# Optimization experiments

Hardware: AMD Instinct MI355X
Metric: run time of the kernel (lower is better)

The kernel has to match this reference:

```python
"""Hybrid decoder block (Griffin-style parallel gated merge of two token mixers).

Per layer:
  h = RMSNorm(x)
  one combined projection h @ w_in -> columns for: DSA attention q/k/v, DSA indexer q/k/weights,
      differential-attention q/k/v, and the two per-branch sigmoid gates
  branch A: DSA sparse attention (indexer I[t,s] = sum_h w[t,h] relu(q_idx[t,h].k_idx[s]),
      causal top-k with k = min(256, L/4), attention over the gathered selected keys)
  branch B: differential attention (softmax(q1 k1) - lambda softmax(q2 k2)) v, headwise RMSNorm
  each branch projected to D_MODEL, merged with per-channel sigmoid gates, one output projection
  x = x + mix ; x = x + SwiGLU(RMSNorm(x)) ; final RMSNorm
Inputs: x (BATCH, SEQ, D_MODEL) float32; positions (BATCH, SEQ) int32; weights stacked on a leading DEPTH axis.
Output: (BATCH, SEQ, D_MODEL).
"""
import math
import jax, jax.numpy as jnp
from jax import lax


D_MODEL = 1024
BATCH = 2
SEQ = 8192
DEPTH = 1

HEAD_DIM = 64
DSA_HEADS = 8
DSA_WIDTH = DSA_HEADS * HEAD_DIM
IDX_HEADS = 8
IDX_DIM = 32
TOPK_MAX = 256
DIFF_HEADS = 4
DIFF_DIM = 64
DIFF_VDIM = 2 * DIFF_DIM
DIFF_QK_WIDTH = DIFF_HEADS * 2 * DIFF_DIM
DIFF_WIDTH = DIFF_HEADS * DIFF_VDIM
DIFF_SUBLN_EPS = 1e-5
N_BRANCH = 2
ROPE_THETA = 500000.0
ROT_FRACTION = 4
ROT_DIM_HEAD = HEAD_DIM // ROT_FRACTION
ROT_DIM_IDX = IDX_DIM // ROT_FRACTION
Q_BLOCK = 128
FFN_MULT = 256
D_FF = -(-8 * D_MODEL // (3 * FFN_MULT)) * FFN_MULT
NORM_EPS = 1e-6

IN_SPLITS = (
    DSA_WIDTH,
    DSA_WIDTH,
    DSA_WIDTH,
    IDX_HEADS * IDX_DIM,
    IDX_DIM,
    IDX_HEADS,
    DIFF_QK_WIDTH,
    DIFF_QK_WIDTH,
    DIFF_WIDTH,
    N_BRANCH * D_MODEL,
)
D_IN = sum(IN_SPLITS)


def rmsnorm(x, g, eps=NORM_EPS):
    xf = x.astype(jnp.float32)
    y = xf * lax.rsqrt(jnp.mean(xf * xf, axis=-1, keepdims=True) + eps)
    return (y * g.astype(jnp.float32)).astype(x.dtype)


def layernorm(x, g, b, eps=NORM_EPS):
    xf = x.astype(jnp.float32)
    mu = jnp.mean(xf, axis=-1, keepdims=True)
    xc = xf - mu
    y = xc * lax.rsqrt(jnp.mean(xc * xc, axis=-1, keepdims=True) + eps)
    return (y * g.astype(jnp.float32) + b.astype(jnp.float32)).astype(x.dtype)


def rope_tables(positions, rot_dim):
    inv_freq = jnp.power(jnp.float32(ROPE_THETA), -jnp.arange(0, rot_dim, 2, dtype=jnp.float32) / rot_dim)
    ang = positions.astype(jnp.float32)[..., None] * inv_freq
    return jnp.cos(ang), jnp.sin(ang)


def apply_partial_rope(x, cos, sin):
    half = cos.shape[-1]
    x1 = x[..., :half]
    x2 = x[..., half:2 * half]
    xp = x[..., 2 * half:]
    c = cos[:, :, None, :].astype(x.dtype)
    s = sin[:, :, None, :].astype(x.dtype)
    return jnp.concatenate([x1 * c - x2 * s, x2 * c + x1 * s, xp], axis=-1)


def split_columns(proj):
    outs = []
    start = 0
    for size in IN_SPLITS:
        outs.append(proj[..., start:start + size])
        start += size
    return outs


def dsa_sparse_attention(q, k, v, q_idx, k_idx, w_idx, n_top):
    B, S = q.shape[0], q.shape[1]
    att_scale = HEAD_DIM ** -0.5
    w_idx = w_idx * (IDX_HEADS ** -0.5 * IDX_DIM ** -0.5)
    s_pos = jnp.arange(S)

    def block(i):
        q0 = i * Q_BLOCK
        qb = lax.dynamic_slice_in_dim(q, q0, Q_BLOCK, axis=1)
        qib = lax.dynamic_slice_in_dim(q_idx, q0, Q_BLOCK, axis=1)
        wib = lax.dynamic_slice_in_dim(w_idx, q0, Q_BLOCK, axis=1)
        t_pos = q0 + jnp.arange(Q_BLOCK)
        causal = s_pos[None, :] <= t_pos[:, None]
        logits = jnp.einsum('bqhd,bsd->bqhs', qib, k_idx)
        score = jnp.einsum('bqhs,bqh->bqs', jax.nn.relu(logits), wib).astype(jnp.float32)
        score = jnp.where(causal[None], score, -jnp.inf)
        _, sel = lax.top_k(score, n_top)
        valid = sel <= t_pos[None, :, None]
        kg = jax.vmap(lambda kb, ib: kb[ib])(k, sel)
        vg = jax.vmap(lambda vb, ib: vb[ib])(v, sel)
        sc = jnp.einsum('bqhd,bqkhd->bhqk', qb, kg).astype(jnp.float32) * att_scale
        sc = jnp.where(valid[:, None], sc, -jnp.inf)
        p = jax.nn.softmax(sc, axis=-1).astype(v.dtype)
        return jnp.einsum('bhqk,bqkhd->bqhd', p, vg)

    out = lax.map(block, jnp.arange(S // Q_BLOCK))
    return jnp.moveaxis(out, 0, 1).reshape(B, S, DSA_WIDTH)


def differential_attention(q, k, v, lam):
    B, S = q.shape[0], q.shape[1]
    scale = DIFF_DIM ** -0.5
    s_pos = jnp.arange(S)

    def block(i):
        q0 = i * Q_BLOCK
        qb = lax.dynamic_slice_in_dim(q, q0, Q_BLOCK, axis=1)
        t_pos = q0 + jnp.arange(Q_BLOCK)
        causal = s_pos[None, :] <= t_pos[:, None]
        sc = jnp.einsum('bqhmd,bshmd->bhmqs', qb, k).astype(jnp.float32) * scale
        sc = jnp.where(causal, sc, -jnp.inf)
        a = jax.nn.softmax(sc, axis=-1)
        a = a[:, :, 0] - lam * a[:, :, 1]
        return jnp.einsum('bhqs,bshe->bqhe', a.astype(v.dtype), v)

    out = lax.map(block, jnp.arange(S // Q_BLOCK))
    return jnp.moveaxis(out, 0, 1).reshape(B, S, DIFF_HEADS, DIFF_VDIM)


def setup_inputs(seed: int = 0) -> dict:
    key = jax.random.key(seed)
    ks = jax.random.split(key, 20)
    f32 = jnp.float32

    def normal(k, shape, std):
        return jax.random.normal(k, shape, dtype=f32) * std

    def gain(k, shape):
        return 1.0 + normal(k, shape, 0.02)

    return {
        'x': normal(ks[0], (BATCH, SEQ, D_MODEL), 1.0),
        'positions': jnp.broadcast_to(jnp.arange(SEQ, dtype=jnp.int32), (BATCH, SEQ)),
        'norm_mix_g': gain(ks[1], (DEPTH, D_MODEL)),
        'w_in': normal(ks[2], (DEPTH, D_MODEL, D_IN), D_MODEL ** -0.5),
        'idx_k_norm_g': gain(ks[3], (DEPTH, IDX_DIM)),
        'idx_k_norm_b': normal(ks[4], (DEPTH, IDX_DIM), 0.02),
        'diff_lambda_q1': normal(ks[5], (DEPTH, DIFF_DIM), 0.1),
        'diff_lambda_k1': normal(ks[6], (DEPTH, DIFF_DIM), 0.1),
        'diff_lambda_q2': normal(ks[7], (DEPTH, DIFF_DIM), 0.1),
        'diff_lambda_k2': normal(ks[8], (DEPTH, DIFF_DIM), 0.1),
        'diff_subln_g': gain(ks[9], (DEPTH, DIFF_VDIM)),
        'gate_b': normal(ks[10], (DEPTH, N_BRANCH * D_MODEL), 0.02),
        'w_branch_dsa': normal(ks[11], (DEPTH, DSA_WIDTH, D_MODEL), DSA_WIDTH ** -0.5),
        'w_branch_diff': normal(ks[12], (DEPTH, DIFF_WIDTH, D_MODEL), DIFF_WIDTH ** -0.5),
        'w_out': normal(ks[13], (DEPTH, D_MODEL, D_MODEL), D_MODEL ** -0.5),
        'norm_ffn_g': gain(ks[14], (DEPTH, D_MODEL)),
        'w_ffn_in': normal(ks[15], (DEPTH, D_MODEL, 2 * D_FF), D_MODEL ** -0.5),
        'w_ffn_out': normal(ks[16], (DEPTH, D_FF, D_MODEL), D_FF ** -0.5),
        'norm_final_g': gain(ks[17], (D_MODEL,)),
    }


def reference(x, positions, norm_mix_g, w_in, idx_k_norm_g, idx_k_norm_b,
              diff_lambda_q1, diff_lambda_k1, diff_lambda_q2, diff_lambda_k2,
              diff_subln_g, gate_b, w_branch_dsa, w_branch_diff, w_out,
              norm_ffn_g, w_ffn_in, w_ffn_out, norm_final_g):
    B, S = x.shape[0], x.shape[1]
    n_top = min(TOPK_MAX, S // 4)
    cos_h, sin_h = rope_tables(positions, ROT_DIM_HEAD)
    cos_i, sin_i = rope_tables(positions, ROT_DIM_IDX)

    for l in range(DEPTH):
        lam_init = 0.8 - 0.6 * math.exp(-0.3 * l)

        h = rmsnorm(x, norm_mix_g[l])
        proj = h @ w_in[l]
        (q_a, k_a, v_a, q_i, k_i, w_i, q_b, k_b, v_b, g) = split_columns(proj)

        q_a = apply_partial_rope(q_a.reshape(B, S, DSA_HEADS, HEAD_DIM), cos_h, sin_h)
        k_a = apply_partial_rope(k_a.reshape(B, S, DSA_HEADS, HEAD_DIM), cos_h, sin_h)
        v_a = v_a.reshape(B, S, DSA_HEADS, HEAD_DIM)
        q_i = apply_partial_rope(q_i.reshape(B, S, IDX_HEADS, IDX_DIM), cos_i, sin_i)
        k_i = layernorm(k_i, idx_k_norm_g[l], idx_k_norm_b[l])
        k_i = apply_partial_rope(k_i[:, :, None, :], cos_i, sin_i)[:, :, 0, :]
        o_a = dsa_sparse_attention(q_a, k_a, v_a, q_i, k_i, w_i, n_top)

        q_b = apply_partial_rope(q_b.reshape(B, S, 2 * DIFF_HEADS, DIFF_DIM), cos_h, sin_h)
        k_b = apply_partial_rope(k_b.reshape(B, S, 2 * DIFF_HEADS, DIFF_DIM), cos_h, sin_h)
        q_b = q_b.reshape(B, S, DIFF_HEADS, 2, DIFF_DIM)
        k_b = k_b.reshape(B, S, DIFF_HEADS, 2, DIFF_DIM)
        v_b = v_b.reshape(B, S, DIFF_HEADS, DIFF_VDIM)
        lam = (jnp.exp(jnp.sum(diff_lambda_q1[l] * diff_lambda_k1[l]).astype(jnp.float32))
               - jnp.exp(jnp.sum(diff_lambda_q2[l] * diff_lambda_k2[l]).astype(jnp.float32))
               + lam_init)
        o_b = differential_attention(q_b, k_b, v_b, lam)
        o_b = rmsnorm(o_b, diff_subln_g[l], eps=DIFF_SUBLN_EPS) * (1.0 - lam_init)
        o_b = o_b.reshape(B, S, DIFF_WIDTH)

        gates = jax.nn.sigmoid(g + gate_b[l]).reshape(B, S, N_BRANCH, D_MODEL)
        merged = (gates[:, :, 0] * (o_a @ w_branch_dsa[l])
                  + gates[:, :, 1] * (o_b @ w_branch_diff[l]))
        x = x + merged @ w_out[l]

        h = rmsnorm(x, norm_ffn_g[l])
        gu = h @ w_ffn_in[l]
        x = x + (jax.nn.silu(gu[..., :D_FF]) * gu[..., D_FF:]) @ w_ffn_out[l]

    return rmsnorm(x, norm_final_g)
```

## Files before the change

### kernel.hip

```cpp
#include <hip/hip_runtime.h>
#include <hip/hip_cooperative_groups.h>
#include <cstdint>
#include <cstdio>

#define DI __device__ __forceinline__
typedef unsigned short bf16_t;
typedef short bf16x8 __attribute__((ext_vector_type(8)));
typedef float f32x16 __attribute__((ext_vector_type(16)));
typedef float f32x4 __attribute__((ext_vector_type(4)));
typedef unsigned u32x4 __attribute__((ext_vector_type(4)));
typedef unsigned long long u64;

constexpr int NB = 2, S = 8192, D = 1024, M = NB * S;
constexpr int NPROJ = 5632, DFF = 2816, NFF1 = 5632;
constexpr float C2 = 0.125f * 1.4426950408889634f;
constexpr float ROPE_THETA = 500000.0f;

constexpr size_t MiB = 1u << 20;
constexpr size_t WS_CTL = 0;
constexpr size_t WS_WT_IN = 1 * MiB, WS_WT_FF1 = 12 * MiB, WS_WT_FF2 = 23 * MiB, WS_WT_OUT = 29 * MiB, WS_WT_DSA = 31 * MiB, WS_WT_DIFF = 32 * MiB;
constexpr size_t WS_ROPE_H = 33 * MiB, WS_ROPE_I = 34 * MiB, WS_ROWSS1 = 34 * MiB + 512 * 1024;
constexpr size_t WS_XN = 36 * MiB, WS_MASK = 36 * MiB, WS_T = 36 * MiB;
constexpr size_t WS_QA = 68 * MiB, WS_KA = 84 * MiB, WS_VA = 100 * MiB, WS_QB = 116 * MiB, WS_KB = 132 * MiB, WS_VB = 148 * MiB;
constexpr size_t WS_QI = 164 * MiB, WS_KI = 172 * MiB, WS_WI = 173 * MiB;
// ... 693 lines not shown
  s16x4 vlo[8],vhi[8]; u32x4 pw0,pw1,pw2,pw3; unsigned long long nw=0ull;
  #define MROT() do{ if(MASKED){ asm volatile("":"+v"(nw)); mlo=(unsigned)nw>>(4*hi); mhi=(unsigned)(nw>>32)>>(4*hi); } }while(0)
  #define PKW(P,B) cvtpk_s(P[B],P[B+1])
  #define PAF(k) __builtin_bit_cast(bf16x8,pw##k)
  #define VFR(i) (bf16x8){vlo[i][0],vlo[i][1],vlo[i][2],vlo[i][3],vhi[i][0],vhi[i][1],vhi[i][2],vhi[i][3]}
  #define PIN(x) asm volatile("":"+v"(x))
  #define MX3(a,b,c) __builtin_fmaxf(__builtin_fmaxf((a),(b)),(c))
  #define GAPA(MF,A0,A1,A2,A3,W0,W1,PW) do{ MF; sacc+=A0; sacc+=A1; sacc+=A2; sacc+=A3; PIN(sacc); W0; W1; PIN(PW); SBAR(); }while(0)
  #define EX(v) __builtin_amdgcn_exp2f(v)
  #define GAPB(MF,X,B,W) do{ MF; X[B]=EX(X[B]); X[B+1]=EX(X[B+1]); X[B+2]=EX(X[B+2]); X[B+3]=EX(X[B+3]); if(MASKED){X[B]=mand(X[B],W,MBIT(B));X[B+1]=mand(X[B+1],W,MBIT(B+1));X[B+2]=mand(X[B+2],W,MBIT(B+2));X[B+3]=mand(X[B+3],W,MBIT(B+3));} PIN(X); SBAR(); }while(0)
  #define VRD(i) do{ vlo[i]=vtr(vp_+(((i)>>2)*4096+((i)&3)*1024)); vhi[i]=vtr(vp_+(((i)>>2)*4096+((i)&3)*1024+512)); }while(0)
  #define KRD(G,j) do{ if(G){ kload2(kf,kp0+sl_next,j); SBAR(); } }while(0)
  #define STEP(C0,C1,P0,P1,t,GK,GV,GL) do{ SBAR(); \
    if(MASKED&&(GV)){ const unsigned vo_=(unsigned)(r32<<10)+8u*(unsigned)((t)+1); asm volatile("global_load_dwordx2 %0, %1, %2":"=&v"(nw):"v"(vo_),"s"(mkw):"memory"); } \
    const lds_cptr vp_=vp0+sl_prev; \
    VRD(0); SBAR(); float sacc=(P0[0]+P0[1]); \
    GAPA(C0=__builtin_amdgcn_mfma_f32_32x32x16_bf16(kf[0],qr[0],negm,0,0,0), P0[2],P0[3],P0[4],P0[5],     pw0[0]=PKW(P0,0), pw0[1]=PKW(P0,2), pw0); \
    VRD(4); SBAR(); GAPA(C1=__builtin_amdgcn_mfma_f32_32x32x16_bf16(kf[1],qr[0],negm,0,0,0), P0[6],P0[7],P0[8],P0[9],     pw0[2]=PKW(P0,4), pw0[3]=PKW(P0,6), pw0); \
    VRD(1); SBAR(); GAPA(C0=__builtin_amdgcn_mfma_f32_32x32x16_bf16(kf[2],qr[1],C0,0,0,0),   P0[10],P0[11],P0[12],P0[13], pw1[0]=PKW(P0,8), pw1[1]=PKW(P0,10), pw1); \
    VRD(5); SBAR(); GAPA(C1=__builtin_amdgcn_mfma_f32_32x32x16_bf16(kf[3],qr[1],C1,0,0,0),   P0[14],P0[15],P1[0],P1[1],   pw1[2]=PKW(P0,12),pw1[3]=PKW(P0,14), pw1); \
    VRD(2); SBAR(); GAPA(C0=__builtin_amdgcn_mfma_f32_32x32x16_bf16(kf[4],qr[2],C0,0,0,0),   P1[2],P1[3],P1[4],P1[5],     pw2[0]=PKW(P1,0), pw2[1]=PKW(P1,2), pw2); \
    VRD(6); SBAR(); GAPA(C1=__builtin_amdgcn_mfma_f32_32x32x16_bf16(kf[5],qr[2],C1,0,0,0),   P1[6],P1[7],P1[8],P1[9],     pw2[2]=PKW(P1,4), pw2[3]=PKW(P1,6), pw2); \
    VRD(3); SBAR(); GAPA(C0=__builtin_amdgcn_mfma_f32_32x32x16_bf16(kf[6],qr[3],C0,0,0,0),   P1[10],P1[11],P1[12],P1[13], pw3[0]=PKW(P1,8), pw3[1]=PKW(P1,10), pw3); \
    VRD(7); SBAR(); GAPA(C1=__builtin_amdgcn_mfma_f32_32x32x16_bf16(kf[7],qr[3],C1,0,0,0),   P1[14],P1[15],0.f,0.f,       pw3[2]=PKW(P1,12),pw3[3]=PKW(P1,14), pw3); \
    l_reg+=sacc; \
    if(GK){DMA_K((t)+3,sl_cur);} if(GV){DMA_V((t)+1,sl_next);} \
    CMASK(C0,C1,t); \
    { float a=MX3(C0[0],C0[1],C1[0]),b=MX3(C0[2],C0[3],C1[1]); a=MX3(a,C1[2],C1[3]); \
      _Pragma("unroll") for(int r=4;r<16;r+=4){a=MX3(a,C0[r],C0[r+1]);b=MX3(b,C0[r+2],C0[r+3]);a=MX3(a,C1[r],C1[r+1]);b=MX3(b,C1[r+2],C1[r+3]);} \
      float rm=__builtin_fmaxf(a,b); { auto rr=__builtin_amdgcn_permlane32_swap(__float_as_uint(rm),__float_as_uint(rm),false,false); rm=__builtin_fmaxf(__uint_as_float(rr[0]),__uint_as_float(rr[1])); } \
      resc=false; \
      if(__builtin_expect(__any(rm>(float)THRL),0)){ const float dl=__builtin_fmaxf(rm,0.f); mhat+=dl; \
        _Pragma("unroll") for(int r=0;r<16;++r){C0[r]-=dl;C1[r]-=dl;} \
        _Pragma("unroll") for(int r=0;r<16;++r)negm[r]=-mhat; asm volatile("":"+v"(negm)); \
        const float f=__builtin_amdgcn_exp2f(-dl); l_reg*=f; if(hi==0)wsf[r32]=f; resc=true; } } \
    SBAR(); \
    GAPB(o[0]=__builtin_amdgcn_mfma_f32_32x32x16_bf16(PAF(0),VFR(0),o[0],0,0,0), C0,0,mlo); \
    GAPB(o[1]=__builtin_amdgcn_mfma_f32_32x32x16_bf16(PAF(0),VFR(4),o[1],0,0,0), C0,4,mlo); \
    KRD(GL,0); GAPB(o[0]=__builtin_amdgcn_mfma_f32_32x32x16_bf16(PAF(1),VFR(1),o[0],0,0,0), C0,8,mlo); \
    KRD(GL,1); GAPB(o[1]=__builtin_amdgcn_mfma_f32_32x32x16_bf16(PAF(1),VFR(5),o[1],0,0,0), C0,12,mlo); \
    KRD(GL,2); GAPB(o[0]=__builtin_amdgcn_mfma_f32_32x32x16_bf16(PAF(2),VFR(2),o[0],0,0,0), C1,0,mhi); \
    KRD(GL,3); GAPB(o[1]=__builtin_amdgcn_mfma_f32_32x32x16_bf16(PAF(2),VFR(6),o[1],0,0,0), C1,4,mhi); \
    GAPB(o[0]=__builtin_amdgcn_mfma_f32_32x32x16_bf16(PAF(3),VFR(3),o[0],0,0,0), C1,8,mhi); \
    GAPB(o[1]=__builtin_amdgcn_mfma_f32_32x32x16_bf16(PAF(3),VFR(7),o[1],0,0,0), C1,12,mhi); \
    }while(0)
  int t=1;
  #undef CMASK
  #define CMASK(P0,P1,t) do{}while(0)
  for(;t+5<NT;t+=2){
    STEP(pB0,pB1,pA0,pA1,t,true,true,true);     WAIT_BAR(2); MROT(); RESC(); ROT();
    STEP(pA0,pA1,pB0,pB1,t+1,true,true,true);   WAIT_BAR(2); MROT(); RESC(); ROT();
  }
  #undef CMASK
  #define CMASK(P0,P1,t) do{ if(!MASKED){ int jb_=(t)-(NT-4); if(jb_>=0)cmask(P0,P1,jb_,qrel,hi);} }while(0)
  #define ENDW(tt) do{ if((tt)+3<NT){WAIT_BAR(2);} else if((tt)+2<NT){WAIT_BAR(1);} else {WAIT_BAR(0);} }while(0)
  for(;t+1<NT;t+=2){
    STEP(pB0,pB1,pA0,pA1,t,(t+3<NT),(t+1<NT),(t+1<NT));       ENDW(t);   MROT(); RESC(); ROT();
    STEP(pA0,pA1,pB0,pB1,t+1,(t+4<NT),(t+2<NT),(t+2<NT));     ENDW(t+1); MROT(); RESC(); ROT();
  }
  STEP(pB0,pB1,pA0,pA1,NT-1,false,false,false); RESC();
  { float sacc=pB0[0]+pB0[1]; _Pragma("unroll") for(int r=2;r<16;++r)sacc+=pB0[r]; _Pragma("unroll") for(int r=0;r<16;++r)sacc+=pB1[r]; l_reg+=sacc;
    pw0=(u32x4){PKW(pB0,0),PKW(pB0,2),PKW(pB0,4),PKW(pB0,6)};pw1=(u32x4){PKW(pB0,8),PKW(pB0,10),PKW(pB0,12),PKW(pB0,14)};pw2=(u32x4){PKW(pB1,0),PKW(pB1,2),PKW(pB1,4),PKW(pB1,6)};pw3=(u32x4){PKW(pB1,8),PKW(pB1,10),PKW(pB1,12),PKW(pB1,14)};
    SBAR(); pv(o,vb0+sl_cur,PAF(0),PAF(1),PAF(2),PAF(3)); }
  #undef PKW
  #undef PAF
  #undef VFR
  #undef PIN
  #undef MX3
  #undef GAPA
  #undef GAPB
  #undef EX
  #undef VRD
  #undef KRD
  #undef STEP
  #undef ENDW
  #undef MROT
  {auto rr=__builtin_amdgcn_permlane32_swap(__float_as_uint(l_reg),__float_as_uint(l_reg),false,false);l_reg=__uint_as_float(rr[0])+__uint_as_float(rr[1]);}
  if(hi==0)wsf[32+r32]=l_reg;asm volatile("s_waitcnt lgkmcnt(0)":::"memory");
  float rli[16];
  #pragma unroll
  for(int r=0;r<16;++r)rli[r]=__builtin_amdgcn_rcpf(wsf[32+crow(r,hi)]);
  bf16*Ow=O+(rowbase+q0+wid*QBLK)*OP;
  { bf16*stg=(bf16*)(shm+LDS_OST)+wid*2048;
    #pragma unroll
    for(int r=0;r<16;++r){const int orow=crow(r,hi);
      #pragma unroll
      for(int d0=0;d0<2;++d0)stg[orow*64+d0*32+r32]=__float2bfloat16(o[d0][r]*rli[r]);}
    asm volatile("s_waitcnt lgkmcnt(0)":::"memory");
    #pragma unroll
    for(int i=0;i<4;++i){const int row=i*8+(lane>>3),ch=lane&7; const u32x4 v=*(const u32x4*)(stg+row*64+ch*8); ATTN_STORE16(Ow+(long)row*OP+ch*8,v);} }
  asm volatile("s_waitcnt lgkmcnt(0)\n\ts_barrier":::"memory");
  #undef DMA_K
  #undef DMA_V
  #undef CMASK
  #undef START
  #undef RESC
  #undef ROT
}
constexpr int ATTN_LDS_BYTES=LDS_BYTES;
#undef SBAR
#undef WAIT_BAR
}
constexpr int IX_SLOT = 8288;
constexpr int IX_BINS = 384;
constexpr int IX_HC_OFF = 4 * IX_SLOT * 4;
constexpr int IX_HC_ROW = 2048, IX_CAP = 256;
constexpr int IX_MB_OFF = IX_HC_OFF + 8 * IX_HC_ROW;
constexpr int IX_CNT_OFF = IX_MB_OFF + 8 * 128 * 8;
constexpr int IX_MM_OFF = IX_CNT_OFF + 32;
constexpr int IX_LDS = IX_MM_OFF + 64;
DI int ix_bin(float x, float lo, float scale) { const int b = (int)((x - lo) * scale); return b > IX_BINS - 1 ? IX_BINS - 1 : b; }
DI float fkey_inv(unsigned k) { return __uint_as_float((k & 0x80000000u) ? (k & 0x7fffffffu) : ~k); }

DI void index_phase(unsigned char* ws, char* ldsc, int G, int bx, const int wid_s, const int sub) {
    const int lane = lane_id_asm(), wid = wid_s, r32 = lane & 31, hi = lane >> 5;
    float* sc = (float*)ldsc;
    char* hcA = ldsc + IX_HC_OFF;
    unsigned* mb32 = (unsigned*)(ldsc + IX_MB_OFF);
    unsigned* cntA = (unsigned*)(ldsc + IX_CNT_OFF);
    unsigned* mmA = (unsigned*)(ldsc + IX_MM_OFF);
    const bf16_t* QI = (const bf16_t*)(ws + WS_QI); const bf16_t* KI = (const bf16_t*)(ws + WS_KI); const float* WI = (const float*)(ws + WS_WI);
    u64* MASK = (u64*)(ws + WS_MASK);
    for (int i = lane; i < IX_BINS; i += 64) ((unsigned*)(hcA + wid * IX_HC_ROW))[i] = 0u;
    for (int i = lane; i < 256; i += 64) mb32[wid * 256 + i] = 0u;
    if (lane == 0) { cntA[wid] = 0u; mmA[2 * wid] = 0xFFFFFFFFu; mmA[2 * wid + 1] = 0u; }
    __syncthreads();
    for (int item = bx; item < 2048; item += G) {
        const int b = item >> 10, j = item & 1023, gA = 2047 - j, gB = j, rowbase = b * S;
        const int nA = 4 * gA + 4, nB = 4 * gB + 4, offB = (nA + 63) & ~63;
        {
            bf16x8 qa0, qa1, qb0, qb1; float wa[16], wb[16];
            { const int row = r32 & 3, head = r32 >> 2;
              const bf16_t* pa = QI + (size_t)(rowbase + 4 * gA + row) * 256 + head * 32 + 8 * hi; qa0 = *(const bf16x8*)pa; qa1 = *(const bf16x8*)(pa + 16);
              const bf16_t* pb = QI + (size_t)(rowbase + 4 * gB + row) * 256 + head * 32 + 8 * hi; qb0 = *(const bf16x8*)pb; qb1 = *(const bf16x8*)(pb + 16); }
#pragma unroll
            for (int jj = 0; jj < 4; ++jj)
#pragma unroll
                for (int row = 0; row < 4; ++row) {
                    wa[4 * jj + row] = WI[(size_t)(rowbase + 4 * gA + row) * 8 + 2 * jj + hi];
                    wb[4 * jj + row] = WI[(size_t)(rowbase + 4 * gB + row) * 8 + 2 * jj + hi];
                }
            const int ntAr = (nA + 31) >> 5, ntB = (nB + 31) >> 5;
            const f32x16 zero = {};
            float mnA0 = INFINITY, mnA1 = INFINITY, mxA0 = -INFINITY, mxA1 = -INFINITY, mnB0 = INFINITY, mnB1 = INFINITY, mxB0 = -INFINITY, mxB1 = -INFINITY;
            const bf16_t* kp = KI + (size_t)(rowbase + 32 * wid + r32) * 32 + 8 * hi;
            bf16x8 k0 = *(const bf16x8*)kp, k1 = *(const bf16x8*)(kp + 16);
            for (int k = wid; k < ntAr; k += 8) {
                const bf16x8 c0 = k0, c1 = k1;
                kp += 8 * 32 * 32;
                if (k + 8 < ntAr) { k0 = *(const bf16x8*)kp; k1 = *(const bf16x8*)(kp + 16); }
                const int key = 32 * k + r32;
                {
                    f32x16 acc = MFMA32(qa0, c0, zero); acc = MFMA32(qa1, c1, acc);
                    float s[4];
#pragma unroll
                    for (int row = 0; row < 4; ++row) {
                        float t = wa[row] * fmaxf(acc[row], 0.f);
                        t += wa[4 + row] * fmaxf(acc[4 + row], 0.f); t += wa[8 + row] * fmaxf(acc[8 + row], 0.f); t += wa[12 + row] * fmaxf(acc[12 + row], 0.f);
                        const auto rr = __builtin_amdgcn_permlane32_swap(__float_as_uint(t), __float_as_uint(t), false, false);
                        s[row] = (__uint_as_float(rr[0]) + __uint_as_float(rr[1])) + 0.0f;
                    }
                    const float v0 = hi ? s[2] : s[0], v1 = hi ? s[3] : s[1];
                    sc[(2 * hi) * IX_SLOT + key] = v0; sc[(2 * hi + 1) * IX_SLOT + key] = v1;
                    mnA0 = fminf(mnA0, v0); mxA0 = fmaxf(mxA0, v0); mnA1 = fminf(mnA1, v1); mxA1 = fmaxf(mxA1, v1);
                }
                if (k < ntB) {
                    f32x16 acc = MFMA32(qb0, c0, zero); acc = MFMA32(qb1, c1, acc);
                    float s[4];
#pragma unroll
                    for (int row = 0; row < 4; ++row) {
                        float t = wb[row] * fmaxf(acc[row], 0.f);
                        t += wb[4 + row] * fmaxf(acc[4 + row], 0.f); t += wb[8 + row] * fmaxf(acc[8 + row], 0.f); t += wb[12 + row] * fmaxf(acc[12 + row], 0.f);
                        const auto rr = __builtin_amdgcn_permlane32_swap(__float_as_uint(t), __float_as_uint(t), false, false);
                        s[row] = (__uint_as_float(rr[0]) + __uint_as_float(rr[1])) + 0.0f;
                    }
                    const float v0 = hi ? s[2] : s[0], v1 = hi ? s[3] : s[1];
                    sc[(2 * hi) * IX_SLOT + offB + key] = v0; sc[(2 * hi + 1) * IX_SLOT + offB + key] = v1;
                    mnB0 = fminf(mnB0, v0); mxB0 = fmaxf(mxB0, v0); mnB1 = fminf(mnB1, v1); mxB1 = fmaxf(mxB1, v1);
                }
            }
#pragma unroll
            for (int o = 1; o < 32; o <<= 1) {
                mnA0 = fminf(mnA0, __shfl_xor(mnA0, o)); mxA0 = fmaxf(mxA0, __shfl_xor(mxA0, o)); mnA1 = fminf(mnA1, __shfl_xor(mnA1, o)); mxA1 = fmaxf(mxA1, __shfl_xor(mxA1, o));
                mnB0 = fminf(mnB0, __shfl_xor(mnB0, o)); mxB0 = fmaxf(mxB0, __shfl_xor(mxB0, o)); mnB1 = fminf(mnB1, __shfl_xor(mnB1, o)); mxB1 = fmaxf(mxB1, __shfl_xor(mxB1, o));
            }
            if (r32 == 0) {
                atomicMin(&mmA[2 * (2 * hi)], fkey(mnA0)); atomicMax(&mmA[2 * (2 * hi) + 1], fkey(mxA0)); atomicMin(&mmA[2 * (2 * hi + 1)], fkey(mnA1)); atomicMax(&mmA[2 * (2 * hi + 1) + 1], fkey(mxA1));
                atomicMin(&mmA[2 * (4 + 2 * hi)], fkey(mnB0)); atomicMax(&mmA[2 * (4 + 2 * hi) + 1], fkey(mxB0)); atomicMin(&mmA[2 * (5 + 2 * hi)], fkey(mnB1)); atomicMax(&mmA[2 * (5 + 2 * hi) + 1], fkey(mxB1));
            }
        }
        __syncthreads();
        if (!(sub & 4)) {
            const int p = wid & 3, h = wid >> 2;
            int bst[2] = {0, 0};
#pragma unroll
            for (int ab = 0; ab < 2 && !(sub & 8); ++ab) {
                const int row = 4 * ab + p, n = 4 * (ab ? gB : gA) + p + 1;
                if (n > 256) {
                    const float* base = sc + p * IX_SLOT + (ab ? offB : 0);
                    const float lo = fkey_inv(mmA[2 * row]), hv = fkey_inv(mmA[2 * row + 1]);
                    const float scale = (hv > lo) ? (float)IX_BINS / (hv - lo) : 0.f;
                    unsigned* hist = (unsigned*)(hcA + row * IX_HC_ROW);
#pragma unroll 2
                    for (int i = 256 * h + lane * 4; i < n; i += 512) {
                        const f32x4 v = *(const f32x4*)(base + i);
#pragma unroll
                        for (int e = 0; e < 4; ++e) if (i + e < n) __hip_atomic_fetch_add(&hist[ix_bin(v[e], lo, scale)], 1u, __ATOMIC_RELAXED, __HIP_MEMORY_SCOPE_WORKGROUP);
                    }
                }
            }
            __syncthreads();
#pragma unroll
            for (int ab = 0; ab < 2 && !(sub & 16); ++ab) {
                const int row = 4 * ab + p, n = 4 * (ab ? gB : gA) + p + 1;
                if (n > 256) {
                    const unsigned* hist = (const unsigned*)(hcA + row * IX_HC_ROW);
                    unsigned hc[6];
#pragma unroll
                    for (int e = 0; e < 6; ++e) hc[e] = hist[6 * lane + e];
                    unsigned Ssum = (hc[0] + hc[1]) + (hc[2] + hc[3]) + (hc[4] + hc[5]);
#pragma unroll
                    for (int o = 1; o < 64; o <<= 1) { const unsigned v = __shfl_down(Ssum, o); if (lane + o < 64) Ssum += v; }
                    const u64 balS = __ballot(Ssum >= 256u);
                    const int Ls = 63 - __clzll((long long)balS);
                    const unsigned Snext = __shfl_down(Ssum, 1);
                    unsigned cum = (lane < 63) ? Snext : 0u; int bsel = 0; bool found = false;
#pragma unroll
                    for (int e = 5; e >= 0; --e) { if (!found) { if (cum + hc[e] >= 256u) { bsel = 6 * lane + e; found = true; } else cum += hc[e]; } }
                    bst[ab] = __shfl(bsel, Ls);
                }
            }
            __syncthreads();
#pragma unroll
            for (int ab = 0; ab < 2 && !(sub & 16); ++ab) {
                const int row = 4 * ab + p, n = 4 * (ab ? gB : gA) + p + 1;
                const float* base = sc + p * IX_SLOT + (ab ? offB : 0);
                u64* mb = (u64*)(mb32 + row * 256);
                if (n > 256) {
                    const float lo = fkey_inv(mmA[2 * row]), hv = fkey_inv(mmA[2 * row + 1]);
                    const float scale = (hv > lo) ? (float)IX_BINS / (hv - lo) : 0.f;
                    const int bstar = bst[ab];
                    uint2* clist = (uint2*)(hcA + row * IX_HC_ROW);
                    for (int c0 = 256 * h; c0 < n; c0 += 512) {
                        float xv[4];
#pragma unroll
                        for (int u = 0; u < 4; ++u) { const int i = c0 + 64 * u + lane; xv[u] = (i < n) ? base[i] : 0.f; }
#pragma unroll
                        for (int u = 0; u < 4; ++u) {
                            const int i = c0 + 64 * u + lane;
                            if (c0 + 64 * u < n) {
                                const int bn = (i < n) ? ix_bin(xv[u], lo, scale) : -1;
                                const u64 bsel64 = __ballot(bn > bstar), bcand = __ballot(bn == bstar);
                                if (lane == 0) mb[(c0 >> 6) + u] = bsel64;
                                if (bcand) {
                                    unsigned pos0 = 0u; if (lane == 0) pos0 = atomicAdd(&cntA[row], (unsigned)__popcll(bcand));
                                    pos0 = __shfl(pos0, 0);
                                    if (bn == bstar) { const unsigned pos = pos0 + (unsigned)__popcll(bcand & ((1ull << lane) - 1ull)); if (pos < (unsigned)IX_CAP) clist[pos] = make_uint2(fkey(xv[u]), (unsigned)i); }
                                }
                            }
                        }
                    }
                } else if (h == 0) {
                    if (lane < 4) { const int lo64 = 64 * lane; mb[lane] = (n - lo64 >= 64) ? ~0ull : (n > lo64 ? ((1ull << (n - lo64)) - 1ull) : 0ull); }
                }
            }
            __syncthreads();
            if (!(sub & 32)) {
                const int row = wid, slot = wid & 3, isB = wid >> 2, t = 4 * (isB ? gB : gA) + slot, n = t + 1;
                const float* base = sc + slot * IX_SLOT + (isB ? offB : 0);
                const size_t R = (size_t)rowbase + t;
                const int nw_all = 4 * (t >> 8) + 4;
                unsigned* mbr = mb32 + row * 256; u64* mb = (u64*)mbr;
                if (n > 256) {
                    const int m = (int)cntA[row];
                    unsigned above = 0u;
                    { const u64 w0 = mb[lane], w1 = mb[64 + lane]; above = (unsigned)(__popcll(w0) + __popcll(w1)); above = wave_sum_u(above); }
                    const int need = 256 - (int)above;
                    uint2* clist = (uint2*)(hcA + row * IX_HC_ROW);
                    if (m <= IX_CAP) {
                        unsigned mu[4], mk[4]; int rank[4];
#pragma unroll
                        for (int q = 0; q < 4; ++q) { mu[q] = 0u; mk[q] = 0u; rank[q] = 0; if (lane + 64 * q < m) { const uint2 e = clist[lane + 64 * q]; mu[q] = e.x; mk[q] = e.y; } }
                        for (int jx = 0; jx < m; ++jx) {
                            const uint2 e = clist[jx];
#pragma unroll
                            for (int q = 0; q < 4; ++q) rank[q] += ((e.x > mu[q]) || (e.x == mu[q] && e.y < mk[q])) ? 1 : 0;
                        }
#pragma unroll
                        for (int q = 0; q < 4; ++q) if (lane + 64 * q < m && rank[q] < need) atomicOr(&mbr[mk[q] >> 5], 1u << (mk[q] & 31u));
                    } else if (!(sub & 64)) {
                        const int bstar = isB ? bst[1] : bst[0];
                        const float lo = fkey_inv(mmA[2 * row]), hv = fkey_inv(mmA[2 * row + 1]);
                        const float scale = (hv > lo) ? (float)IX_BINS / (hv - lo) : 0.f;
                        unsigned* hist = (unsigned*)(hcA + row * IX_HC_ROW); uint2* clist2 = (uint2*)(hcA + row * IX_HC_ROW + IX_BINS * 4);
                        for (int i = lane; i < IX_BINS; i += 64) hist[i] = 0u;
                        __builtin_amdgcn_fence(__ATOMIC_ACQ_REL, "workgroup");
#pragma unroll 2
                        for (int i = lane * 4; i < n; i += 256) {
                            const f32x4 v = *(const f32x4*)(base + i);
#pragma unroll
                            for (int e = 0; e < 4; ++e) if (i + e < n) {
                                const float tt = (v[e] - lo) * scale; const int bn = (int)tt > IX_BINS - 1 ? IX_BINS - 1 : (int)tt;
                                if (bn == bstar) { const int sb = (int)((tt - (float)bstar) * (float)IX_BINS); __hip_atomic_fetch_add(&hist[sb > IX_BINS - 1 ? IX_BINS - 1 : sb], 1u, __ATOMIC_RELAXED, __HIP_MEMORY_SCOPE_WORKGROUP); }
                            }
                        }
                        __builtin_amdgcn_fence(__ATOMIC_ACQ_REL, "workgroup");
                        unsigned hc[6];
#pragma unroll
                        for (int e = 0; e < 6; ++e) hc[e] = hist[6 * lane + e];
                        unsigned Ssum = (hc[0] + hc[1]) + (hc[2] + hc[3]) + (hc[4] + hc[5]);
#pragma unroll
                        for (int o = 1; o < 64; o <<= 1) { const unsigned v = __shfl_down(Ssum, o); if (lane + o < 64) Ssum += v; }
                        const u64 balS = __ballot(Ssum >= (unsigned)need);
                        const int Ls = 63 - __clzll((long long)balS);
                        const unsigned Snext = __shfl_down(Ssum, 1);
                        unsigned cum = (lane < 63) ? Snext : 0u; int bsel = 0; unsigned abv = 0u; bool found = false;
#pragma unroll
                        for (int e = 5; e >= 0; --e) { if (!found) { if (cum + hc[e] >= (unsigned)need) { bsel = 6 * lane + e; abv = cum; found = true; } else cum += hc[e]; } }
                        const int b2 = __shfl(bsel, Ls); const int need2 = need - (int)__shfl(abv, Ls);
                        int m2 = 0;
                        for (int c0 = 0; c0 < n; c0 += 64) {
                            const int i = c0 + lane; const float xx = (i < n) ? base[i] : 0.f;
                            const float tt = (xx - lo) * scale; const int bn = (int)tt > IX_BINS - 1 ? IX_BINS - 1 : (int)tt;
                            int sb = (int)((tt - (float)bstar) * (float)IX_BINS); sb = sb > IX_BINS - 1 ? IX_BINS - 1 : sb;
                            const bool inb = (i < n) && bn == bstar;
                            const u64 bup = __ballot(inb && sb > b2), bcd = __ballot(inb && sb == b2);
                            if (lane == 0 && bup) mb[c0 >> 6] |= bup;
// ... 225 lines not shown
                        *(u32x4*)(G + (size_t)row * 2048 + 128 * bj) = pack8(v0, v1);
                    }
            }
        }
    }
};
template <int PASS> struct EpiBranch {
    static constexpr bool PERM = true, AFTER_DRAIN = false;
    unsigned char* ws;
    DI void operator()(const f32x4 (&acc)[2][2][4][2], const Unit& u, int wr, int wc, int fr, int fq) const {
        const int row0 = u.pm * 256 + wr * 64 + fr, col0 = u.pn * 256 + wc * 32 + 8 * fq;
        const bf16_t* G = (const bf16_t*)(ws + WS_G) + (PASS - 1) * 1024 + col0; bf16_t* T = (bf16_t*)(ws + WS_T) + col0; bf16_t* MG = (bf16_t*)(ws + WS_MERGED) + col0;
#pragma unroll
        for (int ai = 0; ai < 2; ++ai)
#pragma unroll
            for (int m = 0; m < 4; ++m) {
                const int row = row0 + ai * 128 + m * 16;
#pragma unroll
                for (int bj = 0; bj < 2; ++bj) {
                    f32x4 g0, g1; unpack8(*(const u32x4*)(G + (size_t)row * 2048 + 128 * bj), g0, g1);
                    f32x4 r0 = g0 * acc[ai][bj][m][0], r1 = g1 * acc[ai][bj][m][1];
                    if (PASS == 2) { f32x4 t0, t1; unpack8(*(const u32x4*)(T + (size_t)row * 1024 + 128 * bj), t0, t1); r0 = r0 + t0; r1 = r1 + t1; }
                    *(u32x4*)((PASS == 1 ? T : MG) + (size_t)row * 1024 + 128 * bj) = pack8(r0, r1);
                }
            }
    }
};
template <bool WITH_BF> struct EpiRes {
    static constexpr bool PERM = false, AFTER_DRAIN = false;
    const float* base; float* dst; bf16_t* xb; float* RS;
    DI void operator()(const f32x4 (&acc)[2][2][4][2], const Unit& u, int wr, int wc, int fr, int fq) const {
        const int row0 = u.pm * 256 + wr * 64 + fr, col0 = u.pn * 256 + wc * 32 + 4 * fq;
#pragma unroll
        for (int ai = 0; ai < 2; ++ai)
#pragma unroll
            for (int m = 0; m < 4; ++m) {
                const int row = row0 + ai * 128 + m * 16; const size_t off = (size_t)row * 1024 + col0; float ss = 0.f;
#pragma unroll
                for (int bj = 0; bj < 2; ++bj)
#pragma unroll
                    for (int n = 0; n < 2; ++n) {
                        const f32x4 v = *(const f32x4*)(base + off + bj * 128 + n * 16) + acc[ai][bj][m][n];
                        *(f32x4*)(dst + off + bj * 128 + n * 16) = v;
                        if (WITH_BF) { uint2 w; w.x = cvtpk(v[0], v[1]); w.y = cvtpk(v[2], v[3]); *(uint2*)(xb + off + bj * 128 + n * 16) = w; }
                        ss += (v[0] * v[0] + v[1] * v[1]) + (v[2] * v[2] + v[3] * v[3]);
                    }
                ss += __shfl_xor(ss, 16); ss += __shfl_xor(ss, 32);
                if (fq == 0) RS[(size_t)row * 16 + u.pn * 4 + wc] = ss;
            }
    }
};
struct EpiFF1 {
    static constexpr bool PERM = true, AFTER_DRAIN = false;
    unsigned char* ws;
    DI void operator()(const f32x4 (&acc)[2][2][4][2], const Unit& u, int wr, int wc, int fr, int fq) const {
        const int row0 = u.pm * 256 + wr * 64 + fr, hc0 = u.pn * 128 + wc * 32 + 8 * fq;
        bf16_t* HF = (bf16_t*)(ws + WS_HF) + hc0; const float* RS = (const float*)(ws + WS_ROWSS1);
#pragma unroll
        for (int ai = 0; ai < 2; ++ai)
#pragma unroll
            for (int m = 0; m < 4; ++m) {
                const int row = row0 + ai * 128 + m * 16;
                const f32x4* rp = (const f32x4*)(RS + (size_t)row * 16); const f32x4 s4 = (rp[0] + rp[1]) + (rp[2] + rp[3]);
                const float rs = 1.0f / sqrtf(((s4[0] + s4[1]) + (s4[2] + s4[3])) * (1.0f / 1024.0f) + 1e-6f);
                f32x4 h0, h1;
#pragma unroll
                for (int i = 0; i < 4; ++i) {
                    const float g0 = acc[ai][0][m][0][i] * rs, g1 = acc[ai][0][m][1][i] * rs;
                    h0[i] = g0 * sigmoidf_(g0) * (acc[ai][1][m][0][i] * rs); h1[i] = g1 * sigmoidf_(g1) * (acc[ai][1][m][1][i] * rs);
                }
                *(u32x4*)(HF + (size_t)row * DFF) = pack8(h0, h1);
            }
    }
};

namespace cg = cooperative_groups;
constexpr int MK_THREADS = 512, MK_LDS = 159744, MK_MISC_OFF = MK_LDS - 64;
static_assert(IX_LDS <= MK_MISC_OFF && XCD_BAR_WORDS * 4 <= 16384 && attn_body::ATTN_LDS_BYTES <= MK_LDS && pg8::STAGE_BYTES <= MK_LDS, "LDS map");
struct MArgs { const float* in[19]; float* out; unsigned char* ws; int ph_lo, ph_hi, sub, pad; };
enum { PH_PRO = 0, PH_INPROJ = 1, PH_IXDIFF = 2, PH_DSACMB = 3, PH_BRANCH = 4, PH_OUT = 5, PH_FF1 = 6, PH_FF2 = 7, PH_FINAL = 8, PH_END = 9 };

DI void prologue_phase(const MArgs& a, char* ldsc, int vcu, int G, const int wid_s) {
    const int lane = lane_id_asm(), wid = wid_s;
    float* scr = (float*)ldsc + wid * (64 * 33);
    const int gw = vcu * 8 + wid, NGW = G * 8;
    unsigned char* ws = a.ws;
    for (int it = gw; it < IT_ALL; it += NGW) {
        int r = it;
        if (r < IT_IN) { transpose_item<1>(a.in[3], 1024, 5416, a.in[2], (bf16_t*)(ws + WS_WT_IN), r, 176, scr, lane); continue; } r -= IT_IN;
        if (r < IT_FF1) { transpose_item<2>(a.in[16], 1024, 5632, a.in[15], (bf16_t*)(ws + WS_WT_FF1), r, 176, scr, lane); continue; } r -= IT_FF1;
        if (r < IT_FF2) { transpose_item<0>(a.in[17], 2816, 1024, nullptr, (bf16_t*)(ws + WS_WT_FF2), r, 32, scr, lane); continue; } r -= IT_FF2;
        if (r < IT_OUT) { transpose_item<0>(a.in[14], 1024, 1024, nullptr, (bf16_t*)(ws + WS_WT_OUT), r, 32, scr, lane); continue; } r -= IT_OUT;
        if (r < IT_DSA) { transpose_item<0>(a.in[12], 512, 1024, nullptr, (bf16_t*)(ws + WS_WT_DSA), r, 32, scr, lane); continue; } r -= IT_DSA;
        transpose_item<0>(a.in[13], 512, 1024, nullptr, (bf16_t*)(ws + WS_WT_DIFF), r, 32, scr, lane);
    }
    const float* x = a.in[0]; const int* pos = (const int*)a.in[1];
    bf16_t* XN = (bf16_t*)(ws + WS_XN); float2* RH = (float2*)(ws + WS_ROPE_H); float2* RI = (float2*)(ws + WS_ROPE_I);
    for (int m = gw; m < M; m += NGW) {
        const f32x4* xr = (const f32x4*)(x + (size_t)m * D) + lane;
        f32x4 v[4]; float s = 0.f;
#pragma unroll
        for (int j = 0; j < 4; ++j) { v[j] = xr[64 * j]; s += (v[j].x * v[j].x + v[j].y * v[j].y) + (v[j].z * v[j].z + v[j].w * v[j].w); }
        const float rstd = 1.0f / sqrtf(wave_sum(s) * (1.f / D) + 1e-6f);
        u64* o8 = (u64*)(XN + (size_t)m * D) + lane;
#pragma unroll
        for (int j = 0; j < 4; ++j) o8[64 * j] = (u64)cvtpk(v[j].x * rstd, v[j].y * rstd) | ((u64)cvtpk(v[j].z * rstd, v[j].w * rstd) << 32);
        if (lane < 12) {
            const float p = (float)pos[m];
            const bool hd = lane < 8; const int j = hd ? lane : lane - 8;
            const float ex = hd ? -(float)(2 * j) / 16.0f : -(float)(2 * j) / 8.0f;
            const float ang = p * powf(ROPE_THETA, ex);
            float2 cs; cs.x = cosf(ang); cs.y = sinf(ang);
            if (hd) RH[(size_t)m * 8 + j] = cs; else RI[(size_t)m * 4 + j] = cs;
        }
    }
}
DI void combine_phase(const MArgs& a, int vcu, int G, const int wid_s) {
    const int lane = lane_id_asm(), gw = vcu * 8 + wid_s, NGW = G * 8;
    const bf16_t* OB1 = (const bf16_t*)((unsigned char*)a.out + DO_OB1); bf16_t* OBN = (bf16_t*)((unsigned char*)a.out + DO_OBN);
    const float s1 = wave_sum(a.in[6][lane] * a.in[7][lane]), s2 = wave_sum(a.in[8][lane] * a.in[9][lane]);
    const float lam = expf(s1) - expf(s2) + 0.2f;
    const float g0 = a.in[10][2 * lane], g1 = a.in[10][2 * lane + 1];
    for (int m = gw; m < M; m += NGW) {
#pragma unroll
        for (int h = 0; h < 4; ++h) {
            const unsigned aw = *(const unsigned*)(OB1 + (size_t)m * 1024 + (2 * h) * 128 + 2 * lane);
            const unsigned cw = *(const unsigned*)(OB1 + (size_t)m * 1024 + (2 * h + 1) * 128 + 2 * lane);
            const float v0 = __uint_as_float(aw << 16) - lam * __uint_as_float(cw << 16), v1 = __uint_as_float(aw & 0xffff0000u) - lam * __uint_as_float(cw & 0xffff0000u);
            const float ss = wave_sum(v0 * v0 + v1 * v1);
            const float rs = 0.8f / sqrtf(ss * (1.f / 128.f) + 1e-5f);
            *(unsigned*)(OBN + (size_t)m * 512 + h * 128 + 2 * lane) = cvtpk(v0 * rs * g0, v1 * rs * g1);
        }
    }
}
DI void final_phase(const MArgs& a, int vcu, int G, const int wid_s) {
    const int lane = lane_id_asm(), gw = vcu * 8 + wid_s, NGW = G * 8;
    const float* RS = (const float*)(a.ws + WS_ROWSS2); const f32x4* gv = (const f32x4*)a.in[18] + lane;
    for (int m = gw; m < M; m += NGW) {
        const f32x4* rp = (const f32x4*)(RS + (size_t)m * 16); const f32x4 s4 = (rp[0] + rp[1]) + (rp[2] + rp[3]);
        const float rs = 1.0f / sqrtf(((s4[0] + s4[1]) + (s4[2] + s4[3])) * (1.0f / 1024.0f) + 1e-6f);
        const f32x4* xi = (const f32x4*)((const float*)(a.ws + WS_X2) + (size_t)m * D) + lane; f32x4* o = (f32x4*)(a.out + (size_t)m * D) + lane;
#pragma unroll
        for (int j = 0; j < 4; ++j) { f32x4 v = xi[64 * j]; v = v * rs * gv[64 * j]; o[64 * j] = v; }
    }
}

__global__ void __launch_bounds__(MK_THREADS, 2) mk_fwd(MArgs a) {
    extern __shared__ __attribute__((aligned(16))) unsigned char lds_raw[];
    PG8_LAS unsigned char* lds = (PG8_LAS unsigned char*)lds_raw;
    unsigned char* ws = a.ws; unsigned char* dob = (unsigned char*)a.out;
    const int G = gridDim.x, bx = blockIdx.x;
    const int wid_s = __builtin_amdgcn_readfirstlane(threadIdx.x >> 6);
    const int vcu = (G % 8 == 0) ? (bx % 8) * (G / 8) + bx / 8 : bx;
#define IN(k) (a.ph_lo <= (k) && (k) < a.ph_hi)
#define SEAM(k) do { if (IN(k) && IN((k) + 1)) xcd_barrier(xbar, leader); } while (0)
    volatile LAS unsigned* misc = (volatile LAS unsigned*)(lds + MK_MISC_OFF);
    if (threadIdx.x < 2) misc[threadIdx.x] = 0u;
    cg::this_grid().sync();
    const bool leader = (wid_s == 0) && (lane_id_asm() == 0);
    const XcdBarrier xbar = xcd_barrier_post((unsigned*)(ws + WS_CTL), misc, leader);
    if (IN(PH_PRO)) prologue_phase(a, (char*)lds_raw, vcu, G, wid_s);
    SEAM(PH_PRO);
    if (IN(PH_INPROJ)) {
        pg8::Gemm g{(const bf16_t*)(ws + WS_XN), (const bf16_t*)(ws + WS_WT_IN), M, NPROJ, 1024}; pg8::StaticOrder So; So.init(M, NPROJ, G, bx);
        EpiIn E{ws, a.in[4], a.in[5], a.in[11]};
        pg8::gemm_phase<EpiIn, pg8::StaticOrder, true, true>(lds, g, So, E, wid_s);
    }
    SEAM(PH_INPROJ);
    if (IN(PH_IXDIFF)) {
        if (a.sub & 1) index_phase(ws, (char*)lds_raw, G, bx, wid_s, a.sub);
        typedef attn_body::bf16 abf;
        for (int L = vcu; L < 256 && (a.sub & 2); L += G) {
            for (int i = 0; i < 4; ++i) {
                int Lo = L; asm volatile("" : "+s"(Lo));
                const int bh = Lo >> 3, s = Lo & 7, b = bh >> 4, p = bh & 15, hm = p >> 1, vh = p & 1, h = hm >> 1;
                const int qb = (i == 0) ? s : (i == 1) ? 15 - s : (i == 2) ? 16 + s : 31 - s;
                attn_body::attn_unit<8, 512, 512, 512, 1024, false>(b, qb, (const abf*)(ws + WS_QB) + hm * 64, (const abf*)(ws + WS_KB) + hm * 64, (const abf*)(ws + WS_VB) + h * 128 + vh * 64,
                                                                (abf*)(dob + DO_OB1) + hm * 128 + vh * 64, nullptr, (char*)lds_raw, wid_s);
            }
        }
    }
    SEAM(PH_IXDIFF);
    if (IN(PH_DSACMB)) {
        typedef attn_body::bf16 abf;
        for (int L = vcu; L < 256; L += G) {
            for (int i = 0; i < 2; ++i) {
                int Lo = L; asm volatile("" : "+s"(Lo));
                const int bh = Lo >> 4, s = Lo & 15, b = bh >> 3, h = bh & 7;
                const int qb = (i == 0) ? s : 31 - s;
                attn_body::attn_unit<8, 512, 512, 512, 512, true>(b, qb, (const abf*)(ws + WS_QA) + h * 64, (const abf*)(ws + WS_KA) + h * 64, (const abf*)(ws + WS_VA) + h * 64,
                                                              (abf*)(dob + DO_OA) + h * 64, (const u64*)(ws + WS_MASK), (char*)lds_raw, wid_s);
            }
        }
        combine_phase(a, vcu, G, wid_s);
    }
    SEAM(PH_DSACMB);
    if (IN(PH_BRANCH)) {
        { pg8::Gemm g{(const bf16_t*)(dob + DO_OA), (const bf16_t*)(ws + WS_WT_DSA), M, 1024, 512}; pg8::StaticOrder So; So.init(M, 1024, G, bx);
          EpiBranch<1> E{ws}; pg8::gemm_phase<EpiBranch<1>, pg8::StaticOrder, true, true>(lds, g, So, E, wid_s); }
        { pg8::Gemm g{(const bf16_t*)(dob + DO_OBN), (const bf16_t*)(ws + WS_WT_DIFF), M, 1024, 512}; pg8::StaticOrder So; So.init(M, 1024, G, bx);
          EpiBranch<2> E{ws}; pg8::gemm_phase<EpiBranch<2>, pg8::StaticOrder, true, true>(lds, g, So, E, wid_s); }
    }
    SEAM(PH_BRANCH);
    if (IN(PH_OUT)) {
        pg8::Gemm g{(const bf16_t*)(ws + WS_MERGED), (const bf16_t*)(ws + WS_WT_OUT), M, 1024, 1024}; pg8::StaticOrder So; So.init(M, 1024, G, bx);
        EpiRes<true> E{a.in[0], a.out, (bf16_t*)(ws + WS_X1B), (float*)(ws + WS_ROWSS1)};
        pg8::gemm_phase<EpiRes<true>, pg8::StaticOrder, true, true>(lds, g, So, E, wid_s);
    }
    SEAM(PH_OUT);
    if (IN(PH_FF1)) {
        pg8::Gemm g{(const bf16_t*)(ws + WS_X1B), (const bf16_t*)(ws + WS_WT_FF1), M, NFF1, 1024}; pg8::StaticOrder So; So.init(M, NFF1, G, bx);
        EpiFF1 E{ws}; pg8::gemm_phase<EpiFF1, pg8::StaticOrder, true, true>(lds, g, So, E, wid_s);
    }
    SEAM(PH_FF1);
    if (IN(PH_FF2)) {
        pg8::Gemm g{(const bf16_t*)(ws + WS_HF), (const bf16_t*)(ws + WS_WT_FF2), M, 1024, DFF}; pg8::StaticOrder So; So.init(M, 1024, G, bx);
        EpiRes<false> E{a.out, (float*)(ws + WS_X2), nullptr, (float*)(ws + WS_ROWSS2)};
        pg8::gemm_phase<EpiRes<false>, pg8::StaticOrder, true, true>(lds, g, So, E, wid_s);
    }
    SEAM(PH_FF2);
    if (IN(PH_FINAL)) final_phase(a, vcu, G, wid_s);
#undef IN
#undef SEAM
}

extern "C" void kernel_launch(void* const* d_in, const int* in_sizes, int n_in, void* d_out, int out_size, void* d_ws, size_t ws_size, hipStream_t stream) {
    if (n_in != 19 || out_size != M * D || ws_size < WS_END) { fprintf(stderr, "kernel_launch: unexpected shapes (n_in %d out %d ws %zu)\n", n_in, out_size, ws_size); return; }
    static int grid = 0;
    if (!grid) {
        if (hipFuncSetAttribute((const void*)mk_fwd, hipFuncAttributeMaxDynamicSharedMemorySize, MK_LDS) != hipSuccess) fprintf(stderr, "kernel_launch: hipFuncSetAttribute failed\n");
        int dev = 0, cus = 0, per_cu = 0;
        hipGetDevice(&dev); hipDeviceGetAttribute(&cus, hipDeviceAttributeMultiprocessorCount, dev);
        if (hipOccupancyMaxActiveBlocksPerMultiprocessor(&per_cu, (const void*)mk_fwd, MK_THREADS, MK_LDS) != hipSuccess || per_cu < 1) { fprintf(stderr, "kernel_launch: occupancy query gave %d\n", per_cu); per_cu = 1; }
        grid = cus * per_cu;
        (void)hipGetLastError();
    }
    if (hipMemsetAsync((char*)d_ws + WS_CTL, 0, 16384, stream) != hipSuccess) { fprintf(stderr, "kernel_launch: memset of the barrier words failed\n"); return; }
    MArgs ma{};
    for (int i = 0; i < 19; ++i) ma.in[i] = (const float*)d_in[i];
    ma.out = (float*)d_out; ma.ws = (unsigned char*)d_ws; ma.ph_lo = 0; ma.ph_hi = PH_END; ma.sub = 3;
    void* args[] = {&ma};
    const hipError_t e = hipLaunchCooperativeKernel((const void*)mk_fwd, dim3(grid), dim3(MK_THREADS), args, MK_LDS, stream);
    if (e != hipSuccess) fprintf(stderr, "kernel_launch: cooperative launch failed: %s (grid %d)\n", hipGetErrorString(e), grid);
}
```

Before: 1.522 ms.

## Zero barrier words in-kernel, pack indexer reduction FMAs, add barrier-only mode

The barrier control words are now zeroed inside the cooperative kernel before the first grid sync, so the separate hipMemsetAsync launch is dropped. The indexer's weighted ReLU reduction is rewritten with two-wide packed FMAs, which may map to packed fp32 instructions, and a redundant +0.0f is removed. A new sub-flag bit (256) turns off all phase work while keeping the barriers, which looks like a timing probe. Zeroing in-kernel relies on the grid sync ordering the writes before the barrier posts.

Measured after the change: 1.498 ms. No clear change (-1.6%).

```diff
diff --git a/kernel.hip b/kernel.hip
--- a/kernel.hip
+++ b/kernel.hip
@@ -869,13 +869,17 @@
                 const int key = 32 * k + r32;
                 {
                     f32x16 acc = MFMA32(qa0, c0, zero); acc = MFMA32(qa1, c1, acc);
-                    float s[4];
+                    attn_body::f32x2_t t01 = {0.f, 0.f}, t23 = {0.f, 0.f};
+#pragma unroll
+                    for (int jj = 0; jj < 4; ++jj) {
+                        const attn_body::f32x2_t r01 = {fmaxf(acc[4 * jj], 0.f), fmaxf(acc[4 * jj + 1], 0.f)}, r23 = {fmaxf(acc[4 * jj + 2], 0.f), fmaxf(acc[4 * jj + 3], 0.f)};
+                        t01 = __builtin_elementwise_fma((attn_body::f32x2_t){wa[4 * jj], wa[4 * jj + 1]}, r01, t01); t23 = __builtin_elementwise_fma((attn_body::f32x2_t){wa[4 * jj + 2], wa[4 * jj + 3]}, r23, t23);
+                    }
+                    float s[4]; const float tt[4] = {t01.x, t01.y, t23.x, t23.y};
 #pragma unroll
                     for (int row = 0; row < 4; ++row) {
-                        float t = wa[row] * fmaxf(acc[row], 0.f);
-                        t += wa[4 + row] * fmaxf(acc[4 + row], 0.f); t += wa[8 + row] * fmaxf(acc[8 + row], 0.f); t += wa[12 + row] * fmaxf(acc[12 + row], 0.f);
-                        const auto rr = __builtin_amdgcn_permlane32_swap(__float_as_uint(t), __float_as_uint(t), false, false);
-                        s[row] = (__uint_as_float(rr[0]) + __uint_as_float(rr[1])) + 0.0f;
+                        const auto rr = __builtin_amdgcn_permlane32_swap(__float_as_uint(tt[row]), __float_as_uint(tt[row]), false, false);
+                        s[row] = __uint_as_float(rr[0]) + __uint_as_float(rr[1]);
                     }
                     const float v0 = hi ? s[2] : s[0], v1 = hi ? s[3] : s[1];
                     sc[(2 * hi) * IX_SLOT + key] = v0; sc[(2 * hi + 1) * IX_SLOT + key] = v1;
@@ -883,13 +887,17 @@
                 }
                 if (k < ntB) {
                     f32x16 acc = MFMA32(qb0, c0, zero); acc = MFMA32(qb1, c1, acc);
-                    float s[4];
+                    attn_body::f32x2_t t01 = {0.f, 0.f}, t23 = {0.f, 0.f};
+#pragma unroll
+                    for (int jj = 0; jj < 4; ++jj) {
+                        const attn_body::f32x2_t r01 = {fmaxf(acc[4 * jj], 0.f), fmaxf(acc[4 * jj + 1], 0.f)}, r23 = {fmaxf(acc[4 * jj + 2], 0.f), fmaxf(acc[4 * jj + 3], 0.f)};
+                        t01 = __builtin_elementwise_fma((attn_body::f32x2_t){wb[4 * jj], wb[4 * jj + 1]}, r01, t01); t23 = __builtin_elementwise_fma((attn_body::f32x2_t){wb[4 * jj + 2], wb[4 * jj + 3]}, r23, t23);
+                    }
+                    float s[4]; const float tt[4] = {t01.x, t01.y, t23.x, t23.y};
 #pragma unroll
                     for (int row = 0; row < 4; ++row) {
-                        float t = wb[row] * fmaxf(acc[row], 0.f);
-                        t += wb[4 + row] * fmaxf(acc[4 + row], 0.f); t += wb[8 + row] * fmaxf(acc[8 + row], 0.f); t += wb[12 + row] * fmaxf(acc[12 + row], 0.f);
-                        const auto rr = __builtin_amdgcn_permlane32_swap(__float_as_uint(t), __float_as_uint(t), false, false);
-                        s[row] = (__uint_as_float(rr[0]) + __uint_as_float(rr[1])) + 0.0f;
+                        const auto rr = __builtin_amdgcn_permlane32_swap(__float_as_uint(tt[row]), __float_as_uint(tt[row]), false, false);
+                        s[row] = __uint_as_float(rr[0]) + __uint_as_float(rr[1]);
                     }
                     const float v0 = hi ? s[2] : s[0], v1 = hi ? s[3] : s[1];
                     sc[(2 * hi) * IX_SLOT + offB + key] = v0; sc[(2 * hi + 1) * IX_SLOT + offB + key] = v1;
@@ -1421,10 +1429,12 @@
     const int G = gridDim.x, bx = blockIdx.x;
     const int wid_s = __builtin_amdgcn_readfirstlane(threadIdx.x >> 6);
     const int vcu = (G % 8 == 0) ? (bx % 8) * (G / 8) + bx / 8 : bx;
-#define IN(k) (a.ph_lo <= (k) && (k) < a.ph_hi)
-#define SEAM(k) do { if (IN(k) && IN((k) + 1)) xcd_barrier(xbar, leader); } while (0)
+#define INR(k) (a.ph_lo <= (k) && (k) < a.ph_hi)
+#define IN(k) (INR(k) && !(a.sub & 256))
+#define SEAM(k) do { if (INR(k) && INR((k) + 1)) xcd_barrier(xbar, leader); } while (0)
     volatile LAS unsigned* misc = (volatile LAS unsigned*)(lds + MK_MISC_OFF);
     if (threadIdx.x < 2) misc[threadIdx.x] = 0u;
+    for (int i = bx * MK_THREADS + (int)threadIdx.x; i < 4096; i += G * MK_THREADS) ((unsigned*)(ws + WS_CTL))[i] = 0u;
     cg::this_grid().sync();
     const bool leader = (wid_s == 0) && (lane_id_asm() == 0);
     const XcdBarrier xbar = xcd_barrier_post((unsigned*)(ws + WS_CTL), misc, leader);
@@ -1490,6 +1500,7 @@
     SEAM(PH_FF2);
     if (IN(PH_FINAL)) final_phase(a, vcu, G, wid_s);
 #undef IN
+#undef INR
 #undef SEAM
 }
 
@@ -1504,7 +1515,6 @@
         grid = cus * per_cu;
         (void)hipGetLastError();
     }
-    if (hipMemsetAsync((char*)d_ws + WS_CTL, 0, 16384, stream) != hipSuccess) { fprintf(stderr, "kernel_launch: memset of the barrier words failed\n"); return; }
     MArgs ma{};
     for (int i = 0; i < 19; ++i) ma.in[i] = (const float*)d_in[i];
     ma.out = (float*)d_out; ma.ws = (unsigned char*)d_ws; ma.ph_lo = 0; ma.ph_hi = PH_END; ma.sub = 3;
```
